# Performance work log

Hardware: AMD Instinct MI355X
Metric: run time of the kernel (lower is better)

Reference implementation:

```python
"""Hybrid decoder block: parallel head groups (Hymba-style) mixing NSA sparse attention and
sliding-window GQA with attention sinks (gpt-oss style), each head group widened with a SiLU gate path.

Inputs:  x (BATCH, SEQ, D_MODEL) float32, plus per-layer parameters stacked on a leading DEPTH axis.
Output:  (BATCH, SEQ, D_MODEL) float32 (after the final RMSNorm).
"""
import jax, jax.numpy as jnp
from jax import lax
import numpy as np

D_MODEL = 2048
BATCH = 8
SEQ = 2048
DEPTH = 1

D_MIX = D_MODEL
ROPE_THETA = 10000.0
RMS_EPS = 1e-6
NEG_INF = -1e30
TINY = 1e-30
Q_BLOCK = 128

WIDTH_A = D_MIX // 2
HEAD_DIM_A = 128
N_HEADS_A = WIDTH_A // HEAD_DIM_A
N_KV_A = 2
GROUP_A = N_HEADS_A // N_KV_A
KV_A = N_KV_A * HEAD_DIM_A
CMP_BLOCK = 32
CMP_STRIDE = 16
CMP_HIDDEN = 256
SEL_BLOCK = 64
SEL_TOPK = 16
SEL_Q_CHUNK = 32
WIN_A = 512
FORCE_SCORE = 1e4

WIDTH_B = D_MIX - WIDTH_A
HEAD_DIM_B = 64
N_HEADS_B = WIDTH_B // HEAD_DIM_B
N_KV_B = 2
GROUP_B = N_HEADS_B // N_KV_B
KV_B = N_KV_B * HEAD_DIM_B
WIN_B = 128

IN_SIZES = (WIDTH_A, KV_A, KV_A, KV_A, KV_A, KV_A, KV_A, WIDTH_A, 3 * N_HEADS_A,
            WIDTH_B, KV_B, KV_B, WIDTH_B)
D_IN = 2 * WIDTH_A + 6 * KV_A + 3 * N_HEADS_A + 2 * WIDTH_B + 2 * KV_B


def _rmsnorm(x, g):
    xf = x.astype(jnp.float32)
    y = xf * lax.rsqrt(jnp.mean(xf * xf, axis=-1, keepdims=True) + RMS_EPS)
    return (y * g.astype(jnp.float32)).astype(x.dtype)


def _heads(t, n, d):
    return t.reshape(t.shape[0], t.shape[1], n, d)


def _rope(x):
    S, d = x.shape[1], x.shape[-1]
    inv = ROPE_THETA ** (-jnp.arange(0, d, 2, dtype=jnp.float32) / d)
    ang = jnp.arange(S, dtype=jnp.float32)[:, None] * inv[None, :]
    cos = jnp.cos(ang)[None, :, None, :]
    sin = jnp.sin(ang)[None, :, None, :]
    xf = x.astype(jnp.float32)
    x1, x2 = xf[..., : d // 2], xf[..., d // 2:]
    return jnp.concatenate([x1 * cos - x2 * sin, x2 * cos + x1 * sin], axis=-1).astype(x.dtype)


def _masked_softmax(s, mask, sink=None):
    s = jnp.where(mask, s.astype(jnp.float32), NEG_INF)
    m = jnp.max(s, axis=-1, keepdims=True)
    if sink is not None:
        m = jnp.maximum(m, sink)
    e = jnp.where(mask, jnp.exp(s - m), 0.0)
    denom = jnp.sum(e, axis=-1, keepdims=True)
    if sink is not None:
        denom = denom + jnp.exp(sink - m)
    return e / jnp.maximum(denom, TINY)


def _compress(kv, pos_emb, w1, w2):
    B, S, Hkv, D = kv.shape
    n_c = (S - CMP_BLOCK) // CMP_STRIDE + 1
    idx = jnp.arange(n_c)[:, None] * CMP_STRIDE + jnp.arange(CMP_BLOCK)[None, :]
    blocks = kv[:, idx] + pos_emb[None, None, :, None, :].astype(kv.dtype)
    flat = blocks.transpose(0, 1, 3, 2, 4).reshape(B, n_c, Hkv, CMP_BLOCK * D)
    return jax.nn.silu(flat @ w1) @ w2


def _compressed_attention(q, kc, vc):
    S, D = q.shape[1], q.shape[-1]
    n_c = kc.shape[1]
    s = jnp.einsum('bskgd,bckd->bkgsc', q, kc) * (D ** -0.5)
    ends = jnp.arange(n_c) * CMP_STRIDE + CMP_BLOCK - 1
    mask = ends[None, :] <= jnp.arange(S)[:, None]
    p = _masked_softmax(s, mask)
    o = jnp.einsum('bkgsc,bckd->bskgd', p.astype(vc.dtype), vc)
    return o, p


def _select_blocks(p_cmp, S):
    n_c = p_cmp.shape[-1]
    n_sel = S // SEL_BLOCK
    c_start = np.arange(n_c) * CMP_STRIDE
    j_start = np.arange(n_sel) * SEL_BLOCK
    overlap = (c_start[:, None] < j_start[None, :] + SEL_BLOCK) & (c_start[:, None] + CMP_BLOCK > j_start[None, :])
    p_sel = jnp.einsum('bkgsc,cj->bksj', p_cmp, jnp.asarray(overlap, jnp.float32))
    t = jnp.arange(S)[:, None]
    j = jnp.arange(n_sel)[None, :]
    cur = t // SEL_BLOCK
    forced = (j == 0) | (j == cur) | (j == cur - 1)
    valid = j * SEL_BLOCK <= t
    score = jnp.where(forced, FORCE_SCORE, jnp.where(valid, p_sel, -1.0))
    _, idx = lax.top_k(score, min(SEL_TOPK, n_sel))
    return idx


def _selected_attention(q, k, v, idx):
    B, S, Hkv, G, D = q.shape
    K = idx.shape[-1]
    n_sel = S // SEL_BLOCK
    n_ch = S // SEL_Q_CHUNK
    kb = k.reshape(B, n_sel, SEL_BLOCK, Hkv, D).transpose(0, 3, 1, 2, 4)
    vb = v.reshape(B, n_sel, SEL_BLOCK, Hkv, D).transpose(0, 3, 1, 2, 4)
    gather = jax.vmap(jax.vmap(lambda blocks, i: blocks[i]))
    scale = D ** -0.5

    def chunk_fn(args):
        qc, ic, tc = args
        kg = gather(kb, ic)
        vg = gather(vb, ic)
        s = jnp.einsum('bckgd,bkcnld->bkgcnl', qc, kg) * scale
        tok = ic[..., None] * SEL_BLOCK + jnp.arange(SEL_BLOCK)
        mask = (tok <= tc[None, None, :, None, None])[:, :, None]
        C = qc.shape[1]
        p = _masked_softmax(s.reshape(B, Hkv, G, C, K * SEL_BLOCK), mask.reshape(B, Hkv, 1, C, K * SEL_BLOCK))
        p = p.reshape(B, Hkv, G, C, K, SEL_BLOCK)
        return jnp.einsum('bkgcnl,bkcnld->bckgd', p.astype(vg.dtype), vg)

    qs = jnp.moveaxis(q.reshape(B, n_ch, SEL_Q_CHUNK, Hkv, G, D), 1, 0)
    ids = jnp.moveaxis(idx.reshape(B, Hkv, n_ch, SEL_Q_CHUNK, K), 2, 0)
    ts = jnp.arange(S).reshape(n_ch, SEL_Q_CHUNK)
    o = lax.map(chunk_fn, (qs, ids, ts))
    return jnp.moveaxis(o, 0, 1).reshape(B, S, Hkv, G, D)


def _banded_attention(q, k, v, window, sink=None):
    B, S, Hkv, G, D = q.shape
    nq = S // Q_BLOCK
    kv_len = window + Q_BLOCK
    pad = ((0, 0), (window, 0), (0, 0), (0, 0))
    idx = jnp.arange(nq)[:, None] * Q_BLOCK + jnp.arange(kv_len)[None, :]
    kb = jnp.pad(k, pad)[:, idx]
    vb = jnp.pad(v, pad)[:, idx]
    qb = q.reshape(B, nq, Q_BLOCK, Hkv, G, D)
    s = jnp.einsum('bnqkgd,bnjkd->bnkgqj', qb, kb) * (D ** -0.5)
    key_pos = idx - window
    q_pos = jnp.arange(S).reshape(nq, Q_BLOCK)
    diff = q_pos[:, :, None] - key_pos[:, None, :]
    mask = ((diff >= 0) & (diff < window) & (key_pos[:, None, :] >= 0))[None, :, None, None]
    sink_b = None if sink is None else sink.astype(jnp.float32)[None, None, :, :, None, None]
    p = _masked_softmax(s, mask, sink_b)
    o = jnp.einsum('bnkgqj,bnjkd->bnqkgd', p.astype(vb.dtype), vb)
    return o.reshape(B, S, Hkv, G, D)


def setup_inputs(seed: int = 0) -> dict:
    key = jax.random.key(seed)
    ks = jax.random.split(key, 12)

    def nrm(k, shape, scale):
        return jax.random.normal(k, shape, jnp.float32) * scale

    flat_in = CMP_BLOCK * HEAD_DIM_A
    return {
        'x': nrm(ks[0], (BATCH, SEQ, D_MODEL), 1.0),
        'w_in': nrm(ks[1], (DEPTH, D_MODEL, D_IN), D_MODEL ** -0.5),
        'cmp_k_w1': nrm(ks[2], (DEPTH, flat_in, CMP_HIDDEN), flat_in ** -0.5),
        'cmp_k_w2': nrm(ks[3], (DEPTH, CMP_HIDDEN, HEAD_DIM_A), CMP_HIDDEN ** -0.5),
        'cmp_v_w1': nrm(ks[4], (DEPTH, flat_in, CMP_HIDDEN), flat_in ** -0.5),
        'cmp_v_w2': nrm(ks[5], (DEPTH, CMP_HIDDEN, HEAD_DIM_A), CMP_HIDDEN ** -0.5),
        'cmp_k_pos': nrm(ks[6], (DEPTH, CMP_BLOCK, HEAD_DIM_A), 0.1),
        'cmp_v_pos': nrm(ks[7], (DEPTH, CMP_BLOCK, HEAD_DIM_A), 0.1),
        'sinks': nrm(ks[8], (DEPTH, N_HEADS_B), 1.0),
        'w_out': nrm(ks[9], (DEPTH, D_MIX, D_MODEL), D_MIX ** -0.5),
        'norm_g': 1.0 + nrm(ks[10], (DEPTH, D_MODEL), 0.01),
        'final_g': 1.0 + nrm(ks[11], (D_MODEL,), 0.01),
    }


def reference(x, w_in, cmp_k_w1, cmp_k_w2, cmp_v_w1, cmp_v_w2, cmp_k_pos, cmp_v_pos, sinks, w_out, norm_g, final_g):
    B, S, _ = x.shape
    offsets = np.cumsum(IN_SIZES)[:-1].tolist()
    for l in range(DEPTH):
        h = _rmsnorm(x, norm_g[l])
        proj = h @ w_in[l]
        (qa, kca, vca, ksa, vsa, kwa, vwa, za, ga,
         qb, kb, vb, zb) = jnp.split(proj, offsets, axis=-1)

        qa = _rope(_heads(qa, N_HEADS_A, HEAD_DIM_A)).reshape(B, S, N_KV_A, GROUP_A, HEAD_DIM_A)
        kc = _compress(_rope(_heads(kca, N_KV_A, HEAD_DIM_A)), cmp_k_pos[l], cmp_k_w1[l], cmp_k_w2[l])
        vc = _compress(_heads(vca, N_KV_A, HEAD_DIM_A), cmp_v_pos[l], cmp_v_w1[l], cmp_v_w2[l])
        o_cmp, p_cmp = _compressed_attention(qa, kc, vc)
        sel_idx = _select_blocks(p_cmp, S)
        o_sel = _selected_attention(qa, _rope(_heads(ksa, N_KV_A, HEAD_DIM_A)), _heads(vsa, N_KV_A, HEAD_DIM_A), sel_idx)
        o_win = _banded_attention(qa, _rope(_heads(kwa, N_KV_A, HEAD_DIM_A)), _heads(vwa, N_KV_A, HEAD_DIM_A), WIN_A)
        gates = jax.nn.sigmoid(ga.astype(jnp.float32)).reshape(B, S, N_KV_A, GROUP_A, 3).astype(x.dtype)
        o_a = gates[..., 0:1] * o_cmp + gates[..., 1:2] * o_sel + gates[..., 2:3] * o_win
        y_a = o_a.reshape(B, S, WIDTH_A) * jax.nn.silu(za)

        qb = _rope(_heads(qb, N_HEADS_B, HEAD_DIM_B)).reshape(B, S, N_KV_B, GROUP_B, HEAD_DIM_B)
        o_b = _banded_attention(qb, _rope(_heads(kb, N_KV_B, HEAD_DIM_B)), _heads(vb, N_KV_B, HEAD_DIM_B),
                                WIN_B, sink=sinks[l].reshape(N_KV_B, GROUP_B))
        y_b = o_b.reshape(B, S, WIDTH_B) * jax.nn.silu(zb)

        x = x + jnp.concatenate([y_a, y_b], axis=-1) @ w_out[l]
    return _rmsnorm(x, final_g)
```

## Files before the change

kernel.hip:

```cpp
#include <hip/hip_runtime.h>
#include <hip/hip_cooperative_groups.h>
#include <cstdio>
namespace cg = cooperative_groups;

#ifndef MULTI_LAUNCH
#define MULTI_LAUNCH 0
#endif

typedef unsigned short bf16_t;
typedef short bf16x8 __attribute__((ext_vector_type(8)));
typedef float f32x4 __attribute__((ext_vector_type(4)));
typedef unsigned u32x4 __attribute__((ext_vector_type(4)));
typedef float f32x16 __attribute__((ext_vector_type(16)));
#define DI __device__ __forceinline__
#define MFMA16(a, b, c) __builtin_amdgcn_mfma_f32_16x16x32_bf16((a), (b), (c), 0, 0, 0)
#define MFMA32(a, b, c) __builtin_amdgcn_mfma_f32_32x32x16_bf16((a), (b), (c), 0, 0, 0)
#define WAIT_V0() asm volatile("s_waitcnt vmcnt(0)" ::: "memory")

constexpr int NTHR = 512;
constexpr int T_TOK = 16384, SEQ = 2048, DM = 2048;
constexpr int N1 = 6144;
constexpr float LOG2E = 1.4426950408889634f;

struct Params {
  const float *x, *w_in, *k_w1, *k_w2, *v_w1, *v_w2, *k_pos, *v_pos, *sinks, *w_out, *norm_g, *final_g;
  float* out;
  char* ws;
  int wv;
  int pad_;
};

constexpr size_t MiB = 1u << 20;
constexpr size_t OFF_HB = 0, OFF_WTIN = 64 * MiB, OFF_WTOUT = 88 * MiB, OFF_W1T = 96 * MiB, OFF_W2T = 100 * MiB, OFF_MISC = 101 * MiB,
                 OFF_QA = 104 * MiB, OFF_KCA = 136 * MiB, OFF_VCA = 144 * MiB, OFF_KSA = 152 * MiB, OFF_VSAT = 160 * MiB, OFF_KWA = 168 * MiB,
                 OFF_VWAT = 176 * MiB, OFF_ZA = 184 * MiB, OFF_GATES = 216 * MiB, OFF_QB = 218 * MiB, OFF_KB = 250 * MiB, OFF_VBT = 254 * MiB,
                 OFF_ZB = 258 * MiB, OFF_KC = 290 * MiB, OFF_VCT = 291 * MiB, OFF_OWIN = 292 * MiB, OFF_Y = 324 * MiB;
constexpr size_t OFF_BAR = 103 * MiB;
constexpr size_t OFF_CPART = 400 * MiB;
constexpr size_t MISC_CTR = 0, MISC_ROWSS = 4096, MISC_BIASP = 128 * 1024, MISC_TAB128 = 256 * 1024, MISC_TAB64 = 256 * 1024 + MiB;

constexpr int SHM_BYTES = 157696;
__shared__ __attribute__((aligned(1024))) char g_shm[SHM_BYTES];

DI unsigned short f2bf(float x) {
  unsigned u = __float_as_uint(x);
  u += 0x7fffu + ((u >> 16) & 1u);
  return (unsigned short)(u >> 16);
}
typedef __bf16 hbf16x2 __attribute__((ext_vector_type(2)));
typedef float f32x2 __attribute__((ext_vector_type(2)));
DI unsigned pack2(float a, float b) {
  f32x2 v = {a, b};
  return __builtin_bit_cast(unsigned, __builtin_convertvector(v, hbf16x2));
}
DI float silu_f(float v) { return v / (1.f + __expf(-v)); }
DI float sigmoid_f(float v) { return 1.f / (1.f + __expf(-v)); }
DI float ex2(float v) { return __builtin_amdgcn_exp2f(v); }
DI int crow(int i, int hh) { return (i & 3) + 8 * (i >> 2) + 4 * hh; }
DI float dpp_xor1(float v) { return __int_as_float(__builtin_amdgcn_mov_dpp(__float_as_int(v), 0xB1, 0xF, 0xF, true)); }
DI float dpp_xor2(float v) { return __int_as_float(__builtin_amdgcn_mov_dpp(__float_as_int(v), 0x4E, 0xF, 0xF, true)); }
DI float xhalf(float v, int r, int hh) {
  int rr = r;
  asm volatile("" : "+v"(rr));
  return __int_as_float(__builtin_amdgcn_ds_bpermute((rr | ((hh ^ 1) << 5)) << 2, __float_as_int(v)));
}
DI int olane() {
  int l;
  asm volatile("v_mbcnt_lo_u32_b32 %0, -1, 0\n\tv_mbcnt_hi_u32_b32 %0, -1, %0" : "=v"(l));
  return l;
}
DI int otid(int wv) { return (wv << 6) | olane(); }
DI float swz_xor(float v, int k) { return v; }
#define SWZ_XOR_F(v, k) __int_as_float(__builtin_amdgcn_ds_swizzle(__float_as_int(v), ((k) << 10) | 0x1F))
#define SWZ_XOR_U(v, k) ((unsigned)__builtin_amdgcn_ds_swizzle((int)(v), ((k) << 10) | 0x1F))

DI int win_col(int np) {
  if (np >= 5912) return -1;
  if (np >= 5888) return np - 5888 + 3584;
  if (np >= 3584) return np + 24;
  bool roped = (np < 1280) || (np >= 1536 && np < 1792) || (np >= 2048 && np < 2304);
  if (!roped) return np;
  int base = np & ~127, pp = np & 127;
  int w = pp >> 6, n = (pp >> 4) & 3, fr = pp & 15;
  int d = ((n & 2) ? 64 : 0) + 32 * w + 16 * (n & 1) + fr;
  return base + d;
}

struct TDesc { const float* src; bf16_t* dst; int ld_src, ld_dst, k0, n0, mode; };
DI void tile_load(const TDesc& d, int tid, f32x4& v0, f32x4& v1) {
  const int n4 = tid & 15, kr = tid >> 4;
  int np = d.n0 + 4 * n4;
  int oc = np;
  if (d.mode == 1) {
    const int q = np & 255;
    np = (np & ~255) + ((q >> 5) & 3) * 64 + (q >> 7) * 32 + ((q >> 4) & 1) * 16 + (q & 15);
    oc = win_col(np);
  }
  v0 = f32x4{0.f, 0.f, 0.f, 0.f};
  v1 = f32x4{0.f, 0.f, 0.f, 0.f};
  if (oc >= 0) {
    v0 = __builtin_nontemporal_load((const f32x4*)(d.src + (size_t)(d.k0 + kr) * d.ld_src + oc));
    v1 = __builtin_nontemporal_load((const f32x4*)(d.src + (size_t)(d.k0 + kr + 32) * d.ld_src + oc));
  }
}
DI void tile_finish(const TDesc& d, int tid, const f32x4& v0, const f32x4& v1) {
  float* tile = (float*)g_shm;
  {
    const int n4 = tid & 15, kr = tid >> 4;
#pragma unroll
    for (int e = 0; e < 4; ++e) {
      tile[(4 * n4 + e) * 65 + kr] = v0[e];
      tile[(4 * n4 + e) * 65 + kr + 32] = v1[e];
    }
  }
  __syncthreads();
  {
    const int k8 = tid & 7, n = tid >> 3;
    const float* t = tile + n * 65 + k8 * 8;
    u32x4 o;
    o[0] = pack2(t[0], t[1]);
    o[1] = pack2(t[2], t[3]);
    o[2] = pack2(t[4], t[5]);
    o[3] = pack2(t[6], t[7]);
    *(u32x4*)(d.dst + (size_t)(d.n0 + n) * d.ld_dst + d.k0 + k8 * 8) = o;
  }
  __syncthreads();
}
DI void tile_decode(const Params& p, int it, TDesc& d) {
  constexpr int I_WIN = 96 * 32, I_WOUT = 32 * 32, I_W1 = 4 * 64, I_W2 = 2 * 4;
  int i = it;
  if (i < I_WIN) { d = TDesc{p.w_in, (bf16_t*)(p.ws + OFF_WTIN), 5912, 2048, (i & 31) * 64, (i >> 5) * 64, 1}; return; }
  i -= I_WIN;
  if (i < I_WOUT) { d = TDesc{p.w_out, (bf16_t*)(p.ws + OFF_WTOUT), 2048, 2048, (i & 31) * 64, (i >> 5) * 64, 0}; return; }
  i -= I_WOUT;
  if (i < 2 * I_W1) {
    const int mat = i / I_W1; i %= I_W1;
    d = TDesc{mat ? p.v_w1 : p.k_w1, (bf16_t*)(p.ws + OFF_W1T) + (size_t)mat * 256 * 4096, 256, 4096, (i & 63) * 64, (i >> 6) * 64, 0};
    return;
  }
  i -= 2 * I_W1;
  {
    const int mat = i / I_W2; i %= I_W2;
    d = TDesc{mat ? p.v_w2 : p.k_w2, (bf16_t*)(p.ws + OFF_W2T) + (size_t)mat * 128 * 256, 128, 256, (i & 3) * 64, (i >> 2) * 64, 0};
  }
}

DI void phase_prep(const Params& p) {
  const int tid = otid(p.wv), wid = tid >> 6, lane = tid & 63;
  char* misc = p.ws + OFF_MISC;
  for (int i = blockIdx.x * NTHR + tid; i < 1024 + T_TOK; i += gridDim.x * NTHR) ((float*)misc)[i] = 0.f;
  {
    float2* t128 = (float2*)(misc + MISC_TAB128);
    for (int i = blockIdx.x * NTHR + tid; i < SEQ * 64; i += gridDim.x * NTHR) {
      int pos = i >> 6, f = i & 63;
      float inv = (float)exp2(-(double)(2 * f) / 128.0 * 13.287712379549449);
      float ang = (float)pos * inv;
      double a = (double)ang;
      double kk = rint(a * 0.15915494309189535);
      float rr = (float)(a - kk * 6.283185307179586);
      t128[i] = make_float2(cosf(rr), sinf(rr));
    }
    float2* t64 = (float2*)(misc + MISC_TAB64);
    for (int i = blockIdx.x * NTHR + tid; i < SEQ * 32; i += gridDim.x * NTHR) {
      int pos = i >> 5, f = i & 31;
      float inv = (float)exp2(-(double)(2 * f) / 64.0 * 13.287712379549449);
      float ang = (float)pos * inv;
      double a = (double)ang;
      double kk = rint(a * 0.15915494309189535);
      float rr = (float)(a - kk * 6.283185307179586);
      t64[i] = make_float2(cosf(rr), sinf(rr));
    }
  }
  {
    bf16_t* hb = (bf16_t*)(p.ws + OFF_HB);
    const float4* g4 = (const float4*)p.norm_g;
    f32x4 nx[8];
    {
      const int row0 = blockIdx.x * 8 + wid;
      if (row0 < T_TOK) {
#pragma unroll
        for (int i = 0; i < 8; ++i) nx[i] = __builtin_nontemporal_load((const f32x4*)(p.x + (size_t)row0 * DM + (lane + 64 * i) * 4));
      }
    }
    for (int row = blockIdx.x * 8 + wid; row < T_TOK; row += gridDim.x * 8) {
      float4 v[8];
      float ss = 0.f;
#pragma unroll
      for (int i = 0; i < 8; ++i) {
        v[i] = make_float4(nx[i][0], nx[i][1], nx[i][2], nx[i][3]);
        ss += v[i].x * v[i].x + v[i].y * v[i].y + v[i].z * v[i].z + v[i].w * v[i].w;
      }
      {
        const int rown = row + gridDim.x * 8;
        if (rown < T_TOK) {
#pragma unroll
          for (int i = 0; i < 8; ++i) nx[i] = __builtin_nontemporal_load((const f32x4*)(p.x + (size_t)rown * DM + (lane + 64 * i) * 4));
        }
      }
      ss += SWZ_XOR_F(ss, 1); ss += SWZ_XOR_F(ss, 2); ss += SWZ_XOR_F(ss, 4); ss += SWZ_XOR_F(ss, 8); ss += SWZ_XOR_F(ss, 16);
      ss += xhalf(ss, lane & 31, lane >> 5);
      float rstd = rsqrtf(ss * (1.f / DM) + 1e-6f);
#pragma unroll
      for (int i = 0; i < 8; ++i) {
        float4 g = g4[lane + 64 * i];
        uint2 o;
        o.x = pack2(v[i].x * rstd * g.x, v[i].y * rstd * g.y);
        o.y = pack2(v[i].z * rstd * g.z, v[i].w * rstd * g.w);
        *(uint2*)(hb + (size_t)row * DM + (lane + 64 * i) * 4) = o;
      }
    }
  }
  {
    constexpr int TOT = 96 * 32 + 32 * 32 + 2 * 4 * 64 + 2 * 2 * 4;
    int it = blockIdx.x;
    TDesc d{}, dn{};
    f32x4 v0, v1, w0, w1;
    if (it < TOT) { tile_decode(p, it, d); tile_load(d, tid, v0, v1); }
    while (it < TOT) {
      const int itn = it + gridDim.x;
      dn = d; w0 = v0; w1 = v1;
      if (itn < TOT) { tile_decode(p, itn, dn); tile_load(dn, tid, w0, w1); }
      tile_finish(d, tid, v0, v1);
      d = dn; v0 = w0; v1 = w1;
      it = itn;
    }
  }
  {
    float* biasp = (float*)(misc + MISC_BIASP);
    float* red = (float*)g_shm;
    for (int it = blockIdx.x; it < 32; it += gridDim.x) {
      int mat = it >> 4, ch = it & 15;
      const float* w1 = mat ? p.v_w1 : p.k_w1;
      const float* pos = mat ? p.v_pos : p.k_pos;
      int n = tid & 255, half = tid >> 8;
      int kb = ch * 256 + half * 128;
      float a = 0.f;
#pragma unroll
      for (int kk = 0; kk < 128; kk += 32) {
        float wv_[32];
#pragma unroll
        for (int u = 0; u < 32; ++u) wv_[u] = w1[(size_t)(kb + kk + u) * 256 + n];
#pragma unroll
        for (int u = 0; u < 32; ++u) a += pos[kb + kk + u] * wv_[u];
      }
      red[tid] = a;
      __syncthreads();
      if (tid < 256) biasp[(mat * 16 + ch) * 256 + tid] = red[tid] + red[tid + 256];
      __syncthreads();
    }
  }
}

DI int lds_byte(int r, int c) {
  int st = (r >> 4) * 2 + (c >> 5), ob = (r & 15) * 64 + (c & 31) * 2;
  return st * 1024 + (ob ^ (((ob >> 9) & 1) << 5));
}
DI void stage_rc(int b, int& R, int& C) {
  int st = b >> 10, sb = b & 1023, swz = sb ^ (((sb >> 9) & 1) << 5);
  R = (st >> 1) * 16 + swz / 64;
  C = (st & 1) * 32 + (swz % 64) / 2;
}

template <bool TRANS = false>
DI void gemm_mainloop(int wv, const bf16_t* __restrict__ Ab, int lda, const bf16_t* __restrict__ Bb, int ldb, int nt, f32x4 (&acc)[8][4], bool active = true) {
  const int tid = otid(wv), wid = tid >> 6, lane = tid & 63, wr = wid >> 2, wc = wid & 3, fr = lane & 15, fq = lane >> 4;
  int sR[4], sC[4];
#pragma unroll
  for (int i = 0; i < 4; ++i) stage_rc(wid * 1024 + i * 8192 + lane * 16, sR[i], sC[i]);
#pragma unroll
  for (int m = 0; m < 8; ++m)
#pragma unroll
    for (int n = 0; n < 4; ++n) acc[m][n] = f32x4{0.f, 0.f, 0.f, 0.f};
#define SA(b) (g_shm + (b) * 65536)
#define SB(b) (g_shm + (b) * 65536 + 32768)
#define GLDS_STAGE(buf, kt)                                                                                                   \
  do {                                                                                                                        \
    _Pragma("unroll") for (int i = 0; i < 4; ++i) {                                                                            \
      __builtin_amdgcn_global_load_lds((const unsigned*)(Ab + (size_t)sR[i] * lda + (kt) * 64 + sC[i]),                        \
                                       (unsigned*)(SA(buf) + wid * 1024 + i * 8192), 16, 0, 0);                                \
      __builtin_amdgcn_global_load_lds((const unsigned*)(Bb + (size_t)sR[i] * ldb + (kt) * 64 + sC[i]),                        \
                                       (unsigned*)(SB(buf) + wid * 1024 + i * 8192), 16, 0, 0);                                \
    }                                                                                                                         \
  } while (0)
#define KSTEP(buf, ks)                                                                                                        \
  do {                                                                                                                        \
    bf16x8 At[8], Bf[4];                                                                                                      \
    _Pragma("unroll") for (int m = 0; m < 8; ++m) At[m] = *(const bf16x8*)(SA(buf) + lds_byte(wr * 128 + m * 16 + fr, (ks) * 32 + fq * 8)); \
    _Pragma("unroll") for (int n = 0; n < 4; ++n) Bf[n] = *(const bf16x8*)(SB(buf) + lds_byte(wc * 64 + n * 16 + fr, (ks) * 32 + fq * 8));  \
    __builtin_amdgcn_s_setprio(1);                                                                                            \
    _Pragma("unroll") for (int m = 0; m < 8; ++m) _Pragma("unroll") for (int n = 0; n < 4; ++n) acc[m][n] = TRANS ? MFMA16(Bf[n], At[m], acc[m][n]) : MFMA16(At[m], Bf[n], acc[m][n]); \
    __builtin_amdgcn_s_setprio(0);                                                                                            \
    __builtin_amdgcn_sched_barrier(0);                                                                                        \
  } while (0)
  GLDS_STAGE(0, 0);
  WAIT_V0();
  __syncthreads();
  for (int t = 0; t < nt; ++t) {
    int cur = t & 1;
    if (t + 1 < nt) GLDS_STAGE(cur ^ 1, t + 1);
    if (active) {
      KSTEP(cur, 0);
      KSTEP(cur, 1);
    }
    WAIT_V0();
    __syncthreads();
  }
#undef KSTEP
#undef GLDS_STAGE
}

#define ROWM(m) ((((m) >> 2) * 128) + wr * 64 + (((m) & 3) * 16))
#define COLN(n) ((((n) >> 1) * 128) + wc * 32 + (((n) & 1) * 16))
template <bool TRANS, bool GATED = false>
DI void gemm_mainloop8(int wv, const bf16_t* __restrict__ A, int lda, const bf16_t* __restrict__ Bt, int ldb, int nt, f32x4 (&acc)[8][4], bool active = true) {
  const int tid = otid(wv), wid = tid >> 6, lane = tid & 63, wr = wid >> 2, wc = wid & 3, fr = lane & 15, fq = lane >> 4;
#define SA8(b, h) (g_shm + ((b) * 2 + (h)) * 16384)
#define SB8(b, h) (g_shm + (4 + (b) * 2 + (h)) * 16384)
  unsigned offA0, offA1, offB0, offB1;
  {
    int r0, c0, r1, c1;
    stage_rc(tid * 16, r0, c0);
    stage_rc(tid * 16 + 8192, r1, c1);
    offA0 = (unsigned)(r0 * lda + c0); offA1 = (unsigned)(r1 * lda + c1);
    offB0 = (unsigned)(r0 * ldb + c0); offB1 = (unsigned)(r1 * ldb + c1);
  }
#define OFFSEL0_lda offA0
#define OFFSEL1_lda offA1
#define OFFSEL0_ldb offB0
#define OFFSEL1_ldb offB1
#define STAGE8(P, BASE, ld, hrow, kt)                                                                                         \
  do {                                                                                                                        \
    const bf16_t* _gb = (BASE) + (size_t)(hrow) * (ld) + (kt) * 64;                                                           \
    __builtin_amdgcn_global_load_lds((const unsigned*)(_gb + OFFSEL0_##ld), (unsigned*)((P) + tid * 16), 16, 0, 0);          \
    __builtin_amdgcn_global_load_lds((const unsigned*)(_gb + OFFSEL1_##ld), (unsigned*)((P) + tid * 16 + 8192), 16, 0, 0);   \
  } while (0)
#define LDA8(dst, b, h)                                                                                                       \
  _Pragma("unroll") for (int m = 0; m < 4; ++m) _Pragma("unroll") for (int k = 0; k < 2; ++k)                                  \
      dst[m][k] = *(const bf16x8*)(SA8(b, h) + lds_byte(wr * 64 + m * 16 + fr, k * 32 + fq * 8))
#define LDB8(dst, b, h)                                                                                                       \
  _Pragma("unroll") for (int n = 0; n < 2; ++n) _Pragma("unroll") for (int k = 0; k < 2; ++k)                                  \
      dst[n][k] = *(const bf16x8*)(SB8(b, h) + lds_byte(wc * 32 + n * 16 + fr, k * 32 + fq * 8))
#define MMA8(ai, bj, At_, Bt_)                                                                                                \
  do {                                                                                                                        \
    if (!GATED || active) {                                                                                                   \
      __builtin_amdgcn_s_setprio(1);                                                                                          \
      _Pragma("unroll") for (int m = 0; m < 4; ++m) _Pragma("unroll") for (int n = 0; n < 2; ++n) _Pragma("unroll") for (int k = 0; k < 2; ++k) \
          acc[(ai) * 4 + m][(bj) * 2 + n] = TRANS ? MFMA16(Bt_[n][k], At_[m][k], acc[(ai) * 4 + m][(bj) * 2 + n])             \
                                                  : MFMA16(At_[m][k], Bt_[n][k], acc[(ai) * 4 + m][(bj) * 2 + n]);             \
      __builtin_amdgcn_s_setprio(0);                                                                                          \
    }                                                                                                                         \
  } while (0)
#define WAITV8(n) asm volatile("s_waitcnt vmcnt(" #n ")" ::: "memory")
#define WAITL8(n) asm volatile("s_waitcnt lgkmcnt(" #n ")" ::: "memory")
#define BAR8 __builtin_amdgcn_s_barrier()
#define SCHED8 __builtin_amdgcn_sched_barrier(0)
#pragma unroll
  for (int m = 0; m < 8; ++m)
#pragma unroll
    for (int n = 0; n < 4; ++n) acc[m][n] = f32x4{0.f, 0.f, 0.f, 0.f};
  bf16x8 At[4][2], B0[2][2], B1[2][2];
  asm volatile("s_waitcnt vmcnt(0) lgkmcnt(0)" ::: "memory");
  BAR8;
  STAGE8(SB8(0, 0), Bt, ldb, 0, 0); STAGE8(SA8(0, 0), A, lda, 0, 0);
  STAGE8(SB8(0, 1), Bt, ldb, 128, 0); STAGE8(SA8(0, 1), A, lda, 128, 0);
  if (wr == 1) BAR8;
  WAITV8(4); BAR8;
  STAGE8(SB8(1, 0), Bt, ldb, 0, 1); STAGE8(SA8(1, 0), A, lda, 0, 1); STAGE8(SB8(1, 1), Bt, ldb, 128, 1);
  WAITV8(6); BAR8;
  for (int t = 0; t < nt - 2; t += 2) {
    LDB8(B0, 0, 0); SCHED8; LDA8(At, 0, 0); STAGE8(SA8(1, 1), A, lda, 128, t + 1);
    WAITL8(8); BAR8; WAITL8(0); MMA8(0, 0, At, B0); BAR8; SCHED8;
    LDB8(B1, 0, 1); STAGE8(SB8(0, 0), Bt, ldb, 0, t + 2);
    BAR8; WAITL8(0); MMA8(0, 1, At, B1); BAR8;
    LDA8(At, 0, 1); STAGE8(SA8(0, 0), A, lda, 0, t + 2);
    BAR8; WAITL8(0); MMA8(1, 0, At, B0); BAR8; SCHED8;
    STAGE8(SB8(0, 1), Bt, ldb, 128, t + 2);
    WAITV8(6); BAR8; MMA8(1, 1, At, B1); BAR8;
    LDB8(B0, 1, 0); SCHED8; LDA8(At, 1, 0); STAGE8(SA8(0, 1), A, lda, 128, t + 2);
    WAITL8(8); BAR8; WAITL8(0); MMA8(0, 0, At, B0); BAR8; SCHED8;
    LDB8(B1, 1, 1); STAGE8(SB8(1, 0), Bt, ldb, 0, t + 3);
    BAR8; WAITL8(0); MMA8(0, 1, At, B1); BAR8;
    LDA8(At, 1, 1); STAGE8(SA8(1, 0), A, lda, 0, t + 3);
    BAR8; WAITL8(0); MMA8(1, 0, At, B0); BAR8; SCHED8;
    STAGE8(SB8(1, 1), Bt, ldb, 128, t + 3);
    WAITV8(6); BAR8; MMA8(1, 1, At, B1); BAR8;
  }
  {
    LDB8(B0, 0, 0); LDA8(At, 0, 0); STAGE8(SA8(1, 1), A, lda, 128, nt - 1);
    BAR8; WAITL8(0); MMA8(0, 0, At, B0); BAR8;
    LDB8(B1, 0, 1); BAR8; WAITL8(0); MMA8(0, 1, At, B1); BAR8;
    LDA8(At, 0, 1); WAITV8(4); BAR8; WAITL8(0); MMA8(1, 0, At, B0); MMA8(1, 1, At, B1); BAR8;
  }
  {
    LDB8(B0, 1, 0); LDA8(At, 1, 0); WAITV8(2); BAR8; WAITL8(0); MMA8(0, 0, At, B0); BAR8;
    LDB8(B1, 1, 1); WAITV8(0); BAR8; WAITL8(0); MMA8(0, 1, At, B1); BAR8;
    LDA8(At, 1, 1); BAR8; WAITL8(0); MMA8(1, 0, At, B0); MMA8(1, 1, At, B1); BAR8;
  }
  if (wr == 0) BAR8;
}

DI void unit_order(int L, int nM, int nN, int& pm, int& pn) {
  const int nwg = nM * nN;
  int wgid = L;
  { const int q = nwg / 8, r = nwg % 8, xcd = wgid % 8, off = wgid / 8; wgid = (xcd < r ? xcd * (q + 1) : r * (q + 1) + (xcd - r) * q) + off; }
  const int nig = 8 * nN, gid = wgid / nig, fm = gid * 8, gsz = (nM - fm) < 8 ? (nM - fm) : 8;
  pm = fm + ((wgid % nig) % gsz);
  pn = (wgid % nig) / gsz;
}

DI void epi_proj(const Params& p, int pm, int pn, f32x4 (&acc)[8][4]) {
  const int tid = otid(p.wv);
  const int wid = tid >> 6, lane = tid & 63, wr = wid >> 2, wc = wid & 3, fr = lane & 15, fq = lane >> 4;
  const int brow = pm * 256;
  const int b = brow >> 11;
  const int srow0 = (brow & 2047) + fq * 4;
  const int trow0 = brow + fq * 4;
  const float2* t128 = (const float2*)(p.ws + OFF_MISC + MISC_TAB128);
  const float2* t64 = (const float2*)(p.ws + OFF_MISC + MISC_TAB64);
  if (pn < 4) {
    bf16_t* qa = (bf16_t*)(p.ws + OFF_QA);
    const int head = pn * 2 + (wc >> 1), w = wc & 1;
    const float sc = 0.08838834764831845f * LOG2E;
#pragma unroll
    for (int mb = 0; mb < 8; mb += 4) {
      float2 csb[4][4][2];
#pragma unroll
      for (int mi = 0; mi < 4; ++mi) {
        const int m = mb + mi;
#pragma unroll
      for (int j = 0; j < 4; ++j)
#pragma unroll
        for (int n = 0; n < 2; ++n) csb[mi][j][n] = t128[(srow0 + ROWM(m) + j) * 64 + 32 * w + 16 * n + fr];
      }
#pragma unroll
      for (int mi = 0; mi < 4; ++mi) {
        const int m = mb + mi;
        float2 (&cs)[4][2] = csb[mi];
#pragma unroll
      for (int j = 0; j < 4; ++j) {
        size_t tk = (size_t)(trow0 + ROWM(m) + j);
#pragma unroll
        for (int n = 0; n < 2; ++n) {
          int d1 = 32 * w + 16 * n + fr;
          float x1 = acc[m][n][j], x2 = acc[m][n + 2][j];
          qa[tk * 1024 + head * 128 + d1] = f2bf((x1 * cs[j][n].x - x2 * cs[j][n].y) * sc);
          qa[tk * 1024 + head * 128 + d1 + 64] = f2bf((x2 * cs[j][n].x + x1 * cs[j][n].y) * sc);
        }
      }
      }
    }
  } else if (pn == 4 || pn == 6 || pn == 8) {
    bf16_t* kd = (bf16_t*)(p.ws + (pn == 4 ? OFF_KCA : (pn == 6 ? OFF_KSA : OFF_KWA)));
    const int h = wc >> 1, w = wc & 1;
#pragma unroll
    for (int mb = 0; mb < 8; mb += 4) {
      float2 csb[4][4][2];
#pragma unroll
      for (int mi = 0; mi < 4; ++mi) {
        const int m = mb + mi;
#pragma unroll
      for (int j = 0; j < 4; ++j)
#pragma unroll
        for (int n = 0; n < 2; ++n) csb[mi][j][n] = t128[(srow0 + ROWM(m) + j) * 64 + 32 * w + 16 * n + fr];
      }
#pragma unroll
      for (int mi = 0; mi < 4; ++mi) {
        const int m = mb + mi;
        float2 (&cs)[4][2] = csb[mi];
#pragma unroll
      for (int j = 0; j < 4; ++j) {
        int s = srow0 + ROWM(m) + j;
        size_t rb = ((size_t)(b * 2 + h) * 2048 + s) * 128;
#pragma unroll
        for (int n = 0; n < 2; ++n) {
          int d1 = 32 * w + 16 * n + fr;
          float x1 = acc[m][n][j], x2 = acc[m][n + 2][j];
          kd[rb + d1] = f2bf(x1 * cs[j][n].x - x2 * cs[j][n].y);
          kd[rb + d1 + 64] = f2bf(x2 * cs[j][n].x + x1 * cs[j][n].y);
        }
      }
      }
    }
  } else if (pn == 5) {
    bf16_t* vd = (bf16_t*)(p.ws + OFF_VCA);
    const int h = wc >> 1, w = wc & 1;
#pragma unroll
    for (int m = 0; m < 8; ++m)
#pragma unroll
      for (int j = 0; j < 4; ++j) {
        int s = srow0 + ROWM(m) + j;
        size_t rb = ((size_t)(b * 2 + h) * 2048 + s) * 128;
#pragma unroll
        for (int n = 0; n < 4; ++n) vd[rb + w * 64 + n * 16 + fr] = f2bf(acc[m][n][j]);
      }
  } else if (pn == 7 || pn == 9) {
    bf16_t* vd = (bf16_t*)(p.ws + (pn == 7 ? OFF_VSAT : OFF_VWAT));
    const int h = wc >> 1, w = wc & 1;
#pragma unroll
    for (int m = 0; m < 8; ++m) {
      int s0 = srow0 + ROWM(m);
#pragma unroll
      for (int n = 0; n < 4; ++n) {
        int d = w * 64 + n * 16 + fr;
        uint2 o;
        o.x = pack2(acc[m][n][0], acc[m][n][1]);
        o.y = pack2(acc[m][n][2], acc[m][n][3]);
        *(uint2*)(vd + ((size_t)(b * 2 + h) * 128 + d) * 2048 + s0) = o;
      }
    }
  } else if ((pn >= 10 && pn < 14) || (pn >= 19 && pn < 23)) {
    bf16_t* zd = (bf16_t*)(p.ws + (pn < 14 ? OFF_ZA : OFF_ZB));
    const int cb = (pn < 14 ? (pn - 10) : (pn - 19)) * 256 + wc * 64;
#pragma unroll
    for (int m = 0; m < 8; ++m)
#pragma unroll
      for (int j = 0; j < 4; ++j) {
        size_t tk = (size_t)(trow0 + ROWM(m) + j);
#pragma unroll
        for (int n = 0; n < 4; ++n) zd[tk * 1024 + cb + n * 16 + fr] = f2bf(silu_f(acc[m][n][j]));
      }
  } else if (pn >= 14 && pn < 18) {
    bf16_t* qb = (bf16_t*)(p.ws + OFF_QB);
    const int head = (pn - 14) * 4 + wc;
    const float sc = 0.125f * LOG2E;
#pragma unroll
    for (int mb = 0; mb < 8; mb += 4) {
      float2 csb[4][4][2];
#pragma unroll
      for (int mi = 0; mi < 4; ++mi) {
        const int m = mb + mi;
#pragma unroll
      for (int j = 0; j < 4; ++j)
#pragma unroll
        for (int n = 0; n < 2; ++n) csb[mi][j][n] = t64[(srow0 + ROWM(m) + j) * 32 + 16 * n + fr];
      }
#pragma unroll
      for (int mi = 0; mi < 4; ++mi) {
        const int m = mb + mi;
        float2 (&cs)[4][2] = csb[mi];
#pragma unroll
      for (int j = 0; j < 4; ++j) {
        size_t tk = (size_t)(trow0 + ROWM(m) + j);
#pragma unroll
        for (int n = 0; n < 2; ++n) {
          int d1 = 16 * n + fr;
          float x1 = acc[m][n][j], x2 = acc[m][n + 2][j];
          qb[tk * 1024 + head * 64 + d1] = f2bf((x1 * cs[j][n].x - x2 * cs[j][n].y) * sc);
          qb[tk * 1024 + head * 64 + d1 + 32] = f2bf((x2 * cs[j][n].x + x1 * cs[j][n].y) * sc);
        }
      }
      }
    }
  } else if (pn == 18) {
    if (wc < 2) {
      bf16_t* kd = (bf16_t*)(p.ws + OFF_KB);
      const int h = wc;
#pragma unroll
      for (int mb = 0; mb < 8; mb += 4) {
        float2 csb[4][4][2];
#pragma unroll
        for (int mi = 0; mi < 4; ++mi) {
          const int m = mb + mi;
#pragma unroll
        for (int j = 0; j < 4; ++j)
#pragma unroll
          for (int n = 0; n < 2; ++n) csb[mi][j][n] = t64[(srow0 + ROWM(m) + j) * 32 + 16 * n + fr];
        }
#pragma unroll
        for (int mi = 0; mi < 4; ++mi) {
          const int m = mb + mi;
          float2 (&cs)[4][2] = csb[mi];
#pragma unroll
        for (int j = 0; j < 4; ++j) {
          int s = srow0 + ROWM(m) + j;
          size_t rb = ((size_t)(b * 2 + h) * 2048 + s) * 64;
#pragma unroll
          for (int n = 0; n < 2; ++n) {
            int d1 = 16 * n + fr;
            float x1 = acc[m][n][j], x2 = acc[m][n + 2][j];
            kd[rb + d1] = f2bf(x1 * cs[j][n].x - x2 * cs[j][n].y);
            kd[rb + d1 + 32] = f2bf(x2 * cs[j][n].x + x1 * cs[j][n].y);
          }
        }
        }
      }
    } else {
      bf16_t* vd = (bf16_t*)(p.ws + OFF_VBT);
      const int h = wc - 2;
#pragma unroll
      for (int m = 0; m < 8; ++m) {
        int s0 = srow0 + ROWM(m);
#pragma unroll
        for (int n = 0; n < 4; ++n) {
          int d = n * 16 + fr;
          uint2 o;
          o.x = pack2(acc[m][n][0], acc[m][n][1]);
          o.y = pack2(acc[m][n][2], acc[m][n][3]);
          *(uint2*)(vd + ((size_t)(b * 2 + h) * 64 + d) * 2048 + s0) = o;
        }
      }
    }
  } else {
    if (wc == 0) {
      float* gd = (float*)(p.ws + OFF_GATES);
#pragma unroll
      for (int m = 0; m < 8; ++m)
#pragma unroll
        for (int j = 0; j < 4; ++j) {
          size_t tk = (size_t)(trow0 + ROWM(m) + j);
#pragma unroll
          for (int n = 0; n < 2; ++n) {
            int c = n * 16 + fr;
            if (c < 24) gd[tk * 24 + c] = sigmoid_f(acc[m][n][j]);
          }
        }
    }
  }
}

DI void phase_proj(const Params& p) {
  const bf16_t* hb = (const bf16_t*)(p.ws + OFF_HB);
  const bf16_t* wtin = (const bf16_t*)(p.ws + OFF_WTIN);
  for (int L = blockIdx.x; L < 64 * 24; L += gridDim.x) {
    int pm, pn;
    unit_order(L, 64, 24, pm, pn);
    f32x4 acc[8][4];
    if (pn == 23) gemm_mainloop8<false, true>(p.wv, hb + (size_t)pm * 256 * DM, DM, wtin + (size_t)pn * 256 * DM, DM, DM / 64, acc, (p.wv & 3) == 0);
    else gemm_mainloop8<false, false>(p.wv, hb + (size_t)pm * 256 * DM, DM, wtin + (size_t)pn * 256 * DM, DM, DM / 64, acc);
    epi_proj(p, pm, pn, acc);
  }
}

template <int ROWS, int D>
DI void load_rows_tile(const bf16_t* __restrict__ src, char* dst, int tid) {
  constexpr int KSTR = D * 2 + 16, CH = D / 8, NI = ROWS * CH / NTHR;
  u32x4 v[NI];
#pragma unroll
  for (int i = 0; i < NI; ++i) v[i] = *(const u32x4*)(src + (tid + i * NTHR) * 8);
#pragma unroll
  for (int i = 0; i < NI; ++i) {
    const int idx = tid + i * NTHR;
    *(u32x4*)(dst + (idx / CH) * KSTR + (idx % CH) * 16) = v[i];
  }
}
template <int D, int NKEY>
DI void load_vt_tile(const bf16_t* __restrict__ srcT, int gstride, char* dst, int tid) {
  constexpr int VSTR = NKEY * 2 + 8, CH = NKEY / 8, NI = D * CH / NTHR;
  u32x4 v[NI];
#pragma unroll
  for (int i = 0; i < NI; ++i) {
    const int idx = tid + i * NTHR;
    v[i] = *(const u32x4*)(srcT + (size_t)(idx / CH) * gstride + (idx % CH) * 8);
  }
#pragma unroll
  for (int i = 0; i < NI; ++i) {
    const int idx = tid + i * NTHR;
    uint2* q = (uint2*)(dst + (idx / CH) * VSTR + (idx % CH) * 16);
    q[0] = make_uint2(v[i][0], v[i][1]);
    q[1] = make_uint2(v[i][2], v[i][3]);
  }
}
DI bf16x8 pack8(const f32x16& x, int s) {
  union { unsigned u[4]; bf16x8 v; } t;
#pragma unroll
  for (int q = 0; q < 4; ++q) t.u[q] = pack2(x[8 * s + 2 * q], x[8 * s + 2 * q + 1]);
  return t.v;
}
DI bf16x8 lds_vfrag(const char* pv) {
  union { uint2 u[2]; bf16x8 v; } t;
  t.u[0] = *(const uint2*)(pv);
  t.u[1] = *(const uint2*)(pv + 16);
  return t.v;
}

template <int D, class VF>
DI void attn_subtile(const char* Ks, const char* Vt, int vstr, const bf16x8* Qf, f32x16* O, float& m, float& l, int r, int hh, VF valid) {
  constexpr int KSTR = D * 2 + 16;
  f32x16 S;
#pragma unroll
  for (int i = 0; i < 16; ++i) S[i] = 0.f;
#pragma unroll
  for (int ks = 0; ks < D / 16; ++ks) {
    bf16x8 kf = *(const bf16x8*)(Ks + r * KSTR + (ks * 16 + hh * 8) * 2);
    S = MFMA32(kf, Qf[ks], S);
  }
  float mx = -1e30f;
#pragma unroll
  for (int i = 0; i < 16; ++i) {
    bool ok = valid(crow(i, hh));
    S[i] = ok ? S[i] : -1e30f;
    mx = fmaxf(mx, S[i]);
  }
  mx = fmaxf(mx, __shfl_xor(mx, 32));
  float mnew = fmaxf(m, mx);
  float alpha = ex2(m - mnew);
  float ps = 0.f;
#pragma unroll
  for (int i = 0; i < 16; ++i) {
    float pv = (S[i] > -1e29f) ? ex2(S[i] - mnew) : 0.f;
    ps += pv;
    S[i] = pv;
  }
  ps += __shfl_xor(ps, 32);
  l = l * alpha + ps;
  m = mnew;
#pragma unroll
  for (int dt = 0; dt < D / 32; ++dt)
#pragma unroll
    for (int i = 0; i < 16; ++i) O[dt][i] *= alpha;
  bf16x8 pf0 = pack8(S, 0), pf1 = pack8(S, 1);
#pragma unroll
  for (int dt = 0; dt < D / 32; ++dt) {
    const char* vrow = Vt + (dt * 32 + r) * vstr + hh * 8;
    bf16x8 v0 = lds_vfrag(vrow);
    bf16x8 v1 = lds_vfrag(vrow + 32);
    O[dt] = MFMA32(v0, pf0, O[dt]);
    O[dt] = MFMA32(v1, pf1, O[dt]);
  }
}

struct PFrag { bf16x8 a0, a1, b0, b1; };
template <int D, class VF>
DI void attn_scores(const char* Ks, const bf16x8* Qf, f32x16* O, float& m, float& l, int r, int hh, bool colsel, bool masked,
                    bool first, VF valid, PFrag& P) {
  constexpr int KSTR = D * 2 + 16;
  f32x16 S0, S1;
#pragma unroll
  for (int i = 0; i < 16; ++i) { S0[i] = 0.f; S1[i] = 0.f; }
  __builtin_amdgcn_s_setprio(1);
#pragma unroll
  for (int ks = 0; ks < D / 16; ++ks) {
    bf16x8 k0 = *(const bf16x8*)(Ks + r * KSTR + (ks * 16 + hh * 8) * 2);
    bf16x8 k1 = *(const bf16x8*)(Ks + (32 + r) * KSTR + (ks * 16 + hh * 8) * 2);
    S0 = MFMA32(k0, Qf[ks], S0);
    S1 = MFMA32(k1, Qf[ks], S1);
  }
  __builtin_amdgcn_s_setprio(0);
  if (masked) {
#pragma unroll
    for (int i = 0; i < 16; ++i) {
      S0[i] = valid(crow(i, hh)) ? S0[i] : -1e30f;
      S1[i] = valid(32 + crow(i, hh)) ? S1[i] : -1e30f;
    }
  }
  if (first || __builtin_amdgcn_ballot_w64(m < -1e29f) != 0ull) {
    float mx = -1e30f;
#pragma unroll
    for (int i = 0; i < 16; ++i) mx = fmaxf(mx, fmaxf(S0[i], S1[i]));
    if (!colsel) mx = -1e30f;
    mx = fmaxf(mx, xhalf(mx, r, hh));
    if (first || m < -1e29f) {
      const float mnew = fmaxf(m, mx);
      l *= ex2(m - mnew);
      m = mnew;
    }
  }
  const float moff = (colsel && m > -1e29f) ? m : 1e30f;
  float ps = 0.f;
#pragma unroll
  for (int i = 0; i < 16; ++i) {
    float p0 = ex2(S0[i] - moff), p1 = ex2(S1[i] - moff);
    ps += p0 + p1;
    S0[i] = p0;
    S1[i] = p1;
  }
  if (__builtin_amdgcn_ballot_w64(ps > 4096.f) != 0ull) {
    const float ps2 = ps + xhalf(ps, r, hh);
    const int e = ps2 > 4096.f ? (int)((__float_as_uint(ps2) >> 23) & 0xffu) - 127 : 0;
    const float sc = __uint_as_float((unsigned)(127 - e) << 23);
    m += (float)e;
    l *= sc;
    ps *= sc;
#pragma unroll
    for (int i = 0; i < 16; ++i) { S0[i] *= sc; S1[i] *= sc; }
#pragma unroll
    for (int dt = 0; dt < D / 32; ++dt)
#pragma unroll
      for (int i = 0; i < 16; ++i) O[dt][i] *= sc;
  }
  l += ps;
  P.a0 = pack8(S0, 0);
  P.a1 = pack8(S0, 1);
  P.b0 = pack8(S1, 0);
  P.b1 = pack8(S1, 1);
}

template <int D>
DI void attn_pv(const char* Vs, f32x16* O, const PFrag& P, int r, int hh) {
  __builtin_amdgcn_s_setprio(1);
#pragma unroll
  for (int dt = 0; dt < D / 32; ++dt) {
    const char* vrow = Vs + (dt * 32 + r) * 144 + hh * 16;
    bf16x8 v0 = *(const bf16x8*)(vrow);
    bf16x8 v1 = *(const bf16x8*)(vrow + 32);
    bf16x8 v2 = *(const bf16x8*)(vrow + 64);
    bf16x8 v3 = *(const bf16x8*)(vrow + 96);
    O[dt] = MFMA32(v0, P.a0, O[dt]);
    O[dt] = MFMA32(v1, P.a1, O[dt]);
    O[dt] = MFMA32(v2, P.b0, O[dt]);
    O[dt] = MFMA32(v3, P.b1, O[dt]);
  }
  __builtin_amdgcn_s_setprio(0);
}

DI void wave_lds_fence() {
  __builtin_amdgcn_fence(__ATOMIC_RELEASE, "wavefront");
  __builtin_amdgcn_wave_barrier();
  __builtin_amdgcn_fence(__ATOMIC_ACQUIRE, "wavefront");
}
template <int G, int ROWB, int NT>
DI void wtile_load(const bf16_t* __restrict__ g0, size_t tstride, char* lw, int lane) {
  u32x4 v[NT];
#pragma unroll
  for (int i = 0; i < NT; ++i) v[i] = __builtin_nontemporal_load((const u32x4*)(g0 + (size_t)i * tstride + lane * 8));
  wave_lds_fence();
#pragma unroll
  for (int i = 0; i < NT; ++i) {
    uint2* q = (uint2*)(lw + (i * G + (lane * 16) / ROWB) * (ROWB + 8) + (lane * 16) % ROWB);
    q[0] = make_uint2(v[i][0], v[i][1]);
    q[1] = make_uint2(v[i][2], v[i][3]);
  }
  wave_lds_fence();
}
template <int G, int ROWB, int NT>
DI void wtile_store(bf16_t* __restrict__ g0, size_t tstride, const char* lw, int lane) {
  wave_lds_fence();
#pragma unroll
  for (int i = 0; i < NT; ++i) {
    const uint2* q = (const uint2*)(lw + (i * G + (lane * 16) / ROWB) * (ROWB + 8) + (lane * 16) % ROWB);
    uint2 a = q[0], b2 = q[1];
    u32x4 v = {a.x, a.y, b2.x, b2.y};
    *(u32x4*)(g0 + (size_t)i * tstride + lane * 8) = v;
  }
}

template <int D>
struct KVPrefetch {
  static constexpr int NC = (64 * D / 8) / NTHR;
  u32x4 k0, k1, v0, v1;
  DI void issue(const bf16_t* __restrict__ ksrc, const bf16_t* __restrict__ vsrcT, int tid) {
    k0 = *(const u32x4*)(ksrc + tid * 8);
    v0 = *(const u32x4*)(vsrcT + (size_t)(tid >> 3) * 2048 + (tid & 7) * 8);
    if constexpr (NC > 1) {
      const int idx = tid + NTHR;
      k1 = *(const u32x4*)(ksrc + idx * 8);
      v1 = *(const u32x4*)(vsrcT + (size_t)(idx >> 3) * 2048 + (idx & 7) * 8);
    }
  }
  DI void commit(char* Ks, char* Vs, int tid) {
    constexpr int KSTR = D * 2 + 16, CH = D / 8;
    {
      *(u32x4*)(Ks + (tid / CH) * KSTR + (tid % CH) * 16) = k0;
      char* q = Vs + (tid >> 3) * 144 + ((tid & 7) >> 1) * 32 + (tid & 1) * 8;
      *(uint2*)q = make_uint2(v0.x, v0.y);
      *(uint2*)(q + 16) = make_uint2(v0.z, v0.w);
    }
    if constexpr (NC > 1) {
      const int idx = tid + NTHR;
      *(u32x4*)(Ks + (idx / CH) * KSTR + (idx % CH) * 16) = k1;
      char* q = Vs + (idx >> 3) * 144 + ((idx & 7) >> 1) * 32 + (idx & 1) * 8;
      *(uint2*)q = make_uint2(v1.x, v1.y);
      *(uint2*)(q + 16) = make_uint2(v1.z, v1.w);
    }
  }
};

DI int next_item(int wv, int* ctr) {
  int* sl = (int*)(g_shm + SHM_BYTES - 16);
  __syncthreads();
  if (otid(wv) == 0) *sl = atomicAdd(ctr, 1);
  __syncthreads();
  int v = *sl;
  return v;
}

DI void item_compress_part(const Params& p, int mat, int mt, int ks) {
  const bf16_t* A = (const bf16_t*)(p.ws + (mat ? OFF_VCA : OFF_KCA)) + (size_t)mt * 256 * 2048 + ks * 1024;
  const bf16_t* w1t = (const bf16_t*)(p.ws + OFF_W1T) + (size_t)mat * 256 * 4096 + ks * 1024;
  f32x4 acc[8][4];
  gemm_mainloop8<false>(p.wv, A, 2048, w1t, 4096, 1024 / 64, acc);
  const int tid = otid(p.wv), wid = tid >> 6, lane = tid & 63, wr = wid >> 2, wc = wid & 3, fr = lane & 15, fq = lane >> 4;
  float* part = (float*)(p.ws + OFF_CPART) + ((size_t)(mat * 4 + ks) * 2048 + mt * 256) * 256;
#pragma unroll
  for (int m = 0; m < 8; ++m)
#pragma unroll
    for (int n = 0; n < 4; ++n)
// ... 794 lines not shown
```

Before: 829.4 us.

## Use fast reciprocal in silu/sigmoid and drop batched RoPE table prefetch

Replaces the IEEE divisions in silu and sigmoid with the hardware approximate reciprocal, which cuts instruction count in the gate epilogues at a small precision cost. It also removes the batching of RoPE cos/sin table loads across four row fragments in the projection epilogues and loads them one fragment at a time. That lowers register pressure in the epilogue but exposes more load latency per fragment.

```diff
diff --git a/kernel.hip b/kernel.hip
--- a/kernel.hip
+++ b/kernel.hip
@@ -53,8 +53,8 @@
   f32x2 v = {a, b};
   return __builtin_bit_cast(unsigned, __builtin_convertvector(v, hbf16x2));
 }
-DI float silu_f(float v) { return v / (1.f + __expf(-v)); }
-DI float sigmoid_f(float v) { return 1.f / (1.f + __expf(-v)); }
+DI float silu_f(float v) { return v * __builtin_amdgcn_rcpf(1.f + __expf(-v)); }
+DI float sigmoid_f(float v) { return __builtin_amdgcn_rcpf(1.f + __expf(-v)); }
 DI float ex2(float v) { return __builtin_amdgcn_exp2f(v); }
 DI int crow(int i, int hh) { return (i & 3) + 8 * (i >> 2) + 4 * hh; }
 DI float dpp_xor1(float v) { return __int_as_float(__builtin_amdgcn_mov_dpp(__float_as_int(v), 0xB1, 0xF, 0xF, true)); }
@@ -422,20 +422,12 @@
     const int head = pn * 2 + (wc >> 1), w = wc & 1;
     const float sc = 0.08838834764831845f * LOG2E;
 #pragma unroll
-    for (int mb = 0; mb < 8; mb += 4) {
-      float2 csb[4][4][2];
-#pragma unroll
-      for (int mi = 0; mi < 4; ++mi) {
-        const int m = mb + mi;
+    for (int m = 0; m < 8; ++m) {
+      float2 cs[4][2];
 #pragma unroll
       for (int j = 0; j < 4; ++j)
 #pragma unroll
-        for (int n = 0; n < 2; ++n) csb[mi][j][n] = t128[(srow0 + ROWM(m) + j) * 64 + 32 * w + 16 * n + fr];
-      }
-#pragma unroll
-      for (int mi = 0; mi < 4; ++mi) {
-        const int m = mb + mi;
-        float2 (&cs)[4][2] = csb[mi];
+        for (int n = 0; n < 2; ++n) cs[j][n] = t128[(srow0 + ROWM(m) + j) * 64 + 32 * w + 16 * n + fr];
 #pragma unroll
       for (int j = 0; j < 4; ++j) {
         size_t tk = (size_t)(trow0 + ROWM(m) + j);
@@ -447,26 +439,17 @@
           qa[tk * 1024 + head * 128 + d1 + 64] = f2bf((x2 * cs[j][n].x + x1 * cs[j][n].y) * sc);
         }
       }
-      }
     }
   } else if (pn == 4 || pn == 6 || pn == 8) {
     bf16_t* kd = (bf16_t*)(p.ws + (pn == 4 ? OFF_KCA : (pn == 6 ? OFF_KSA : OFF_KWA)));
     const int h = wc >> 1, w = wc & 1;
 #pragma unroll
-    for (int mb = 0; mb < 8; mb += 4) {
-      float2 csb[4][4][2];
-#pragma unroll
-      for (int mi = 0; mi < 4; ++mi) {
-        const int m = mb + mi;
+    for (int m = 0; m < 8; ++m) {
+      float2 cs[4][2];
 #pragma unroll
       for (int j = 0; j < 4; ++j)
 #pragma unroll
-        for (int n = 0; n < 2; ++n) csb[mi][j][n] = t128[(srow0 + ROWM(m) + j) * 64 + 32 * w + 16 * n + fr];
-      }
-#pragma unroll
-      for (int mi = 0; mi < 4; ++mi) {
-        const int m = mb + mi;
-        float2 (&cs)[4][2] = csb[mi];
+        for (int n = 0; n < 2; ++n) cs[j][n] = t128[(srow0 + ROWM(m) + j) * 64 + 32 * w + 16 * n + fr];
 #pragma unroll
       for (int j = 0; j < 4; ++j) {
         int s = srow0 + ROWM(m) + j;
@@ -479,7 +462,6 @@
           kd[rb + d1 + 64] = f2bf(x2 * cs[j][n].x + x1 * cs[j][n].y);
         }
       }
-      }
     }
   } else if (pn == 5) {
     bf16_t* vd = (bf16_t*)(p.ws + OFF_VCA);
@@ -524,20 +506,12 @@
     const int head = (pn - 14) * 4 + wc;
     const float sc = 0.125f * LOG2E;
 #pragma unroll
-    for (int mb = 0; mb < 8; mb += 4) {
-      float2 csb[4][4][2];
-#pragma unroll
-      for (int mi = 0; mi < 4; ++mi) {
-        const int m = mb + mi;
+    for (int m = 0; m < 8; ++m) {
+      float2 cs[4][2];
 #pragma unroll
       for (int j = 0; j < 4; ++j)
 #pragma unroll
-        for (int n = 0; n < 2; ++n) csb[mi][j][n] = t64[(srow0 + ROWM(m) + j) * 32 + 16 * n + fr];
-      }
-#pragma unroll
-      for (int mi = 0; mi < 4; ++mi) {
-        const int m = mb + mi;
-        float2 (&cs)[4][2] = csb[mi];
+        for (int n = 0; n < 2; ++n) cs[j][n] = t64[(srow0 + ROWM(m) + j) * 32 + 16 * n + fr];
 #pragma unroll
       for (int j = 0; j < 4; ++j) {
         size_t tk = (size_t)(trow0 + ROWM(m) + j);
@@ -549,27 +523,18 @@
           qb[tk * 1024 + head * 64 + d1 + 32] = f2bf((x2 * cs[j][n].x + x1 * cs[j][n].y) * sc);
         }
       }
-      }
     }
   } else if (pn == 18) {
     if (wc < 2) {
       bf16_t* kd = (bf16_t*)(p.ws + OFF_KB);
       const int h = wc;
 #pragma unroll
-      for (int mb = 0; mb < 8; mb += 4) {
-        float2 csb[4][4][2];
-#pragma unroll
-        for (int mi = 0; mi < 4; ++mi) {
-          const int m = mb + mi;
+      for (int m = 0; m < 8; ++m) {
+        float2 cs[4][2];
 #pragma unroll
         for (int j = 0; j < 4; ++j)
 #pragma unroll
-          for (int n = 0; n < 2; ++n) csb[mi][j][n] = t64[(srow0 + ROWM(m) + j) * 32 + 16 * n + fr];
-        }
-#pragma unroll
-        for (int mi = 0; mi < 4; ++mi) {
-          const int m = mb + mi;
-          float2 (&cs)[4][2] = csb[mi];
+          for (int n = 0; n < 2; ++n) cs[j][n] = t64[(srow0 + ROWM(m) + j) * 32 + 16 * n + fr];
 #pragma unroll
         for (int j = 0; j < 4; ++j) {
           int s = srow0 + ROWM(m) + j;
@@ -581,7 +546,6 @@
             kd[rb + d1] = f2bf(x1 * cs[j][n].x - x2 * cs[j][n].y);
             kd[rb + d1 + 32] = f2bf(x2 * cs[j][n].x + x1 * cs[j][n].y);
           }
-        }
         }
       }
     } else {
```

After: 819.5 us. About the same (-1.2%).
